# Kernel optimization log

Measured on AMD Instinct MI355X. Metric: run time of the kernel, lower is better.

Reference implementation:

```python
import numpy as np
import jax, jax.numpy as jnp
from jax import lax

D_MODEL = 2048
BATCH = 4
SEQ = 2048
DEPTH = 1

MEM_LEN = 256
NSA_HEADS = 16
NSA_GROUPS = 4
NSA_REP = NSA_HEADS // NSA_GROUPS
NSA_DK = 128
NSA_DV = 128
CMP_LEN = 32
CMP_STRIDE = 16
CMP_HIDDEN = 1024
SEL_LEN = 64
SEL_TOPK = 16
WIN = 512
WIN_QB = 128
SEL_QB = 32
RET_HEADS = 8
RET_DK = 128
RET_DV = 256
RET_CHUNK = 128
ROPE_BASE = 10000.0
X_HEADS = 4
X_DH = 128
D_FF = 4 * D_MODEL
EPS = 1e-6
NEG = -1e30
NSA_Q = NSA_HEADS * NSA_DK
NSA_KW = NSA_GROUPS * NSA_DK
NSA_VW = NSA_GROUPS * NSA_DV
NSA_GATE = NSA_HEADS * 3
RET_QK = RET_HEADS * RET_DK
RET_V = RET_HEADS * RET_DV
IN_SIZES = (NSA_Q, NSA_KW, NSA_VW, NSA_KW, NSA_VW, NSA_KW, NSA_VW, NSA_GATE,
            RET_QK, RET_QK, RET_V, RET_V, D_MODEL, D_MODEL)
IN_WIDTH = sum(IN_SIZES)


def rmsnorm(x, w):
    xf = x.astype(jnp.float32)
    y = xf * lax.rsqrt(jnp.mean(xf * xf, axis=-1, keepdims=True) + EPS)
    return (y * w.astype(jnp.float32)).astype(x.dtype)


def masked_softmax(s, mask):
    p = jax.nn.softmax(jnp.where(mask, s, NEG), axis=-1)
    return p * mask


def split_in(z):
    offs = np.cumsum(np.array(IN_SIZES))[:-1]
    return jnp.split(z, offs, axis=-1)


def nsa_compress(k, pe, w1, w2):
    B, T, G, d = k.shape
    n_cmp = (T - CMP_LEN) // CMP_STRIDE + 1
    idx = np.arange(n_cmp)[:, None] * CMP_STRIDE + np.arange(CMP_LEN)[None, :]
    blk = k[:, idx] + pe[None, None, :, None, :]
    blk = blk.transpose(0, 1, 3, 2, 4).reshape(B, n_cmp, G, CMP_LEN * d)
    return jax.nn.silu(blk @ w1) @ w2


def cmp_attention(q, kc, vc):
    T, n_cmp = q.shape[1], kc.shape[1]
    s = jnp.einsum('btgrd,bcgd->bgrtc', q, kc).astype(jnp.float32) * (NSA_DK ** -0.5)
    t = jnp.arange(T)
    end = jnp.arange(n_cmp) * CMP_STRIDE + CMP_LEN - 1
    mask = end[None, :] <= t[:, None]
    p = masked_softmax(s, mask)
    o = jnp.einsum('bgrtc,bcgd->btgrd', p.astype(vc.dtype), vc)
    return o, p


def select_blocks(p_cmp, T):
    n_cmp = p_cmp.shape[-1]
    n_sel = T // SEL_LEN
    cs = np.arange(n_cmp) * CMP_STRIDE
    js = np.arange(n_sel) * SEL_LEN
    ov = ((cs[:, None] < js[None, :] + SEL_LEN) & (cs[:, None] + CMP_LEN > js[None, :])).astype(np.float32)
    imp = jnp.einsum('bgrtc,cj->bgtj', p_cmp, jnp.asarray(ov))
    t = jnp.arange(T)
    cur = t // SEL_LEN
    j = jnp.arange(n_sel)
    forced = (j[None, :] == 0) | (j[None, :] == cur[:, None]) | (j[None, :] == cur[:, None] - 1)
    future = j[None, :] > cur[:, None]
    imp = jnp.where(forced, jnp.inf, jnp.where(future, -jnp.inf, imp))
    _, idx = lax.top_k(imp, min(SEL_TOPK, n_sel))
    return idx


def sel_attention(q, ks, vs, idx):
    B, T, G, R, d = q.shape
    dv = vs.shape[-1]
    n_sel = T // SEL_LEN
    n = idx.shape[-1]
    kb = ks.reshape(B, n_sel, SEL_LEN, G, d).transpose(0, 3, 1, 2, 4).reshape(B * G, n_sel, SEL_LEN, d)
    vb = vs.reshape(B, n_sel, SEL_LEN, G, dv).transpose(0, 3, 1, 2, 4).reshape(B * G, n_sel, SEL_LEN, dv)
    nq = T // SEL_QB
    qx = q.reshape(B, nq, SEL_QB, G, R, d).transpose(1, 0, 2, 3, 4, 5)
    ix = idx.reshape(B * G, nq, SEL_QB, n).transpose(1, 0, 2, 3)
    gather = jax.vmap(lambda tab, ii: tab[ii])

    def one(args):
        qb, ib, start = args
        kg = gather(kb, ib).reshape(B, G, SEL_QB, n * SEL_LEN, d)
        vg = gather(vb, ib).reshape(B, G, SEL_QB, n * SEL_LEN, dv)
        s = jnp.einsum('bqgrd,bgqkd->bgrqk', qb, kg).astype(jnp.float32) * (NSA_DK ** -0.5)
        tq = start + jnp.arange(SEL_QB)
        tk = (ib.reshape(B, G, SEL_QB, n)[..., None] * SEL_LEN + jnp.arange(SEL_LEN)).reshape(B, G, SEL_QB, n * SEL_LEN)
        mask = (tk <= tq[None, None, :, None])[:, :, None]
        p = masked_softmax(s, mask)
        return jnp.einsum('bgrqk,bgqkd->bqgrd', p.astype(vg.dtype), vg)

    o = lax.map(one, (qx, ix, jnp.arange(nq) * SEL_QB))
    return o.transpose(1, 0, 2, 3, 4, 5).reshape(B, T, G, R, dv)


def win_attention(q, kw, vw):
    B, T, G, R, d = q.shape
    nb = T // WIN_QB
    P = WIN // WIN_QB

    def band(x):
        xp = jnp.pad(x, ((0, 0), (WIN, 0), (0, 0), (0, 0))).reshape(B, nb + P, WIN_QB, G, x.shape[-1])
        return jnp.concatenate([xp[:, j:j + nb] for j in range(P + 1)], axis=2)

    kb, vb = band(kw), band(vw)
    qb = q.reshape(B, nb, WIN_QB, G, R, d)
    s = jnp.einsum('bnqgrd,bnkgd->bgrnqk', qb, kb).astype(jnp.float32) * (NSA_DK ** -0.5)
    blk = jnp.arange(nb)[:, None] * WIN_QB
    tq = blk + jnp.arange(WIN_QB)[None, :]
    tk = blk - WIN + jnp.arange((P + 1) * WIN_QB)[None, :]
    diff = tq[:, :, None] - tk[:, None, :]
    mask = (diff >= 0) & (diff < WIN) & (tk[:, None, :] >= 0)
    p = masked_softmax(s, mask)
    o = jnp.einsum('bgrnqk,bnkgd->bnqgrd', p.astype(vb.dtype), vb)
    return o.reshape(B, T, G, R, vw.shape[-1])


def rotary(x):
    T, d = x.shape[1], x.shape[-1]
    inv = ROPE_BASE ** (-jnp.arange(0, d, 2, dtype=jnp.float32) / d)
    ang = jnp.arange(T, dtype=jnp.float32)[:, None] * inv[None, :]
    cos, sin = jnp.cos(ang)[None, :, None, :], jnp.sin(ang)[None, :, None, :]
    xf = x.astype(jnp.float32)
    x1, x2 = xf[..., 0::2], xf[..., 1::2]
    return jnp.stack([x1 * cos - x2 * sin, x1 * sin + x2 * cos], axis=-1).reshape(xf.shape)


def retention(q, k, v, gn_w):
    B, T, H, dk = q.shape
    dv = v.shape[-1]
    C = RET_CHUNK
    nc = T // C
    qf = rotary(q)
    kf = rotary(k) * (dk ** -0.5)
    log_g = jnp.log1p(-jnp.exp2(-5.0 - jnp.arange(H, dtype=jnp.float32)))
    i = jnp.arange(C, dtype=jnp.float32)
    rel = i[:, None] - i[None, :]
    decay = jnp.where(rel >= 0, jnp.exp(log_g[:, None, None] * jnp.maximum(rel, 0.0)), 0.0)
    qc = qf.reshape(B, nc, C, H, dk)
    kc = kf.reshape(B, nc, C, H, dk)
    vc = v.astype(jnp.float32).reshape(B, nc, C, H, dv)
    s = jnp.einsum('bnchd,bnmhd->bhncm', qc, kc) * decay[:, None]
    o_intra = jnp.einsum('bhncm,bnmhe->bnche', s, vc)
    w_k = jnp.exp(log_g[:, None] * (C - 1 - i)[None, :])
    kv = jnp.einsum('bnmhd,bnmhe,hm->nbhde', kc, vc, w_k)
    g_chunk = jnp.exp(log_g * C)

    def step(state, kv_n):
        return state * g_chunk[None, :, None, None] + kv_n, state

    _, prev = lax.scan(step, jnp.zeros((B, H, dk, dv), jnp.float32), kv)
    w_q = jnp.exp(log_g[:, None] * (i + 1.0)[None, :])
    o_inter = jnp.einsum('bnchd,nbhde->bnche', qc, prev) * w_q.T[None, None, :, :, None]
    o = (o_intra + o_inter).reshape(B, T, H, dv)
    mu = jnp.mean(o, axis=-1, keepdims=True)
    var = jnp.mean(jnp.square(o - mu), axis=-1, keepdims=True)
    o = ((o - mu) * lax.rsqrt(var + EPS)).reshape(B, T, H * dv) * gn_w.astype(jnp.float32)
    return o.astype(v.dtype)


def hybrid_layer(h, mem, attn_norm_w, w_in, cmp_pe_k, cmp_w1_k, cmp_w2_k, cmp_pe_v, cmp_w1_v, cmp_w2_v,
                 w_a, ret_gn_w, w_b, w_out, x_norm_w, mem_norm_w, wq_x, wk_x, wv_x, wo_x,
                 mlp_norm_w, w_up, w_down):
    B, T, _ = h.shape
    G, R = NSA_GROUPS, NSA_REP
    n = rmsnorm(h, attn_norm_w)
    (q_n, k_c, v_c, k_s, v_s, k_w, v_w, g_nsa,
     q_r, k_r, v_r, g_r, gate_a, gate_b) = split_in(n @ w_in)
    q_n = q_n.reshape(B, T, G, R, NSA_DK)
    kv = lambda a, d: a.reshape(B, T, G, d)
    kc = nsa_compress(kv(k_c, NSA_DK), cmp_pe_k, cmp_w1_k, cmp_w2_k)
    vc = nsa_compress(kv(v_c, NSA_DV), cmp_pe_v, cmp_w1_v, cmp_w2_v)
    o_cmp, p_cmp = cmp_attention(q_n, kc, vc)
    idx = select_blocks(p_cmp, T)
    o_sel = sel_attention(q_n, kv(k_s, NSA_DK), kv(v_s, NSA_DV), idx)
    o_win = win_attention(q_n, kv(k_w, NSA_DK), kv(v_w, NSA_DV))
    g3 = jax.nn.sigmoid(g_nsa).reshape(B, T, G, R, 3)
    o_nsa = (g3[..., 0:1] * o_cmp + g3[..., 1:2] * o_sel + g3[..., 2:3] * o_win).reshape(B, T, NSA_HEADS * NSA_DV)
    o_ret = retention(q_r.reshape(B, T, RET_HEADS, RET_DK), k_r.reshape(B, T, RET_HEADS, RET_DK),
                      v_r.reshape(B, T, RET_HEADS, RET_DV), ret_gn_w)
    o_ret = jax.nn.silu(g_r) * o_ret
    merged = jax.nn.sigmoid(gate_a) * (o_nsa @ w_a) + jax.nn.sigmoid(gate_b) * (o_ret @ w_b)
    h = h + merged @ w_out
    nx = rmsnorm(h, x_norm_w)
    m = rmsnorm(mem, mem_norm_w)
    qx = (nx @ wq_x).reshape(B, T, X_HEADS, X_DH)
    kx = (m @ wk_x).reshape(B, m.shape[1], X_HEADS, X_DH)
    vx = (m @ wv_x).reshape(B, m.shape[1], X_HEADS, X_DH)
    sx = jnp.einsum('bthd,bmhd->bhtm', qx, kx).astype(jnp.float32) * (X_DH ** -0.5)
    px = jax.nn.softmax(sx, axis=-1).astype(vx.dtype)
    ox = jnp.einsum('bhtm,bmhd->bthd', px, vx).reshape(B, T, X_HEADS * X_DH)
    h = h + ox @ wo_x
    nm = rmsnorm(h, mlp_norm_w)
    h = h + jnp.square(jax.nn.relu(nm @ w_up)) @ w_down
    return h


def setup_inputs(seed: int = 0) -> dict:
    key = jax.random.key(seed)
    ks = iter(jax.random.split(key, 32))
    L = DEPTH
    f32 = jnp.float32

    def w(shape, fan_in):
        return jax.random.normal(next(ks), shape, f32) * (fan_in ** -0.5)

    def gain(shape):
        return 1.0 + 0.1 * jax.random.normal(next(ks), shape, f32)

    return {
        "x": jax.random.normal(next(ks), (BATCH, SEQ, D_MODEL), f32),
        "mem": jax.random.normal(next(ks), (BATCH, MEM_LEN, D_MODEL), f32),
        "attn_norm_w": gain((L, D_MODEL)),
        "w_in": w((L, D_MODEL, IN_WIDTH), D_MODEL),
        "cmp_pe_k": 0.02 * jax.random.normal(next(ks), (L, CMP_LEN, NSA_DK), f32),
        "cmp_w1_k": w((L, CMP_LEN * NSA_DK, CMP_HIDDEN), CMP_LEN * NSA_DK),
        "cmp_w2_k": w((L, CMP_HIDDEN, NSA_DK), CMP_HIDDEN),
        "cmp_pe_v": 0.02 * jax.random.normal(next(ks), (L, CMP_LEN, NSA_DV), f32),
        "cmp_w1_v": w((L, CMP_LEN * NSA_DV, CMP_HIDDEN), CMP_LEN * NSA_DV),
        "cmp_w2_v": w((L, CMP_HIDDEN, NSA_DV), CMP_HIDDEN),
        "w_a": w((L, NSA_HEADS * NSA_DV, D_MODEL), NSA_HEADS * NSA_DV),
        "ret_gn_w": gain((L, RET_V)),
        "w_b": w((L, RET_V, D_MODEL), RET_V),
        "w_out": w((L, D_MODEL, D_MODEL), D_MODEL),
        "x_norm_w": gain((L, D_MODEL)),
        "mem_norm_w": gain((L, D_MODEL)),
        "wq_x": w((L, D_MODEL, X_HEADS * X_DH), D_MODEL),
        "wk_x": w((L, D_MODEL, X_HEADS * X_DH), D_MODEL),
        "wv_x": w((L, D_MODEL, X_HEADS * X_DH), D_MODEL),
        "wo_x": w((L, X_HEADS * X_DH, D_MODEL), X_HEADS * X_DH),
# ... rest of the reference not shown
```

## Files before the change

kernel.hip:

```cpp
#include <hip/hip_runtime.h>
#include <hip/hip_cooperative_groups.h>
#include <cstdio>
namespace cg = cooperative_groups;

#ifndef ONE_LAUNCH
#define ONE_LAUNCH 1
#endif

#define DI __device__ __forceinline__
typedef unsigned short bfr;
using bf16x8 = __attribute__((ext_vector_type(8))) short;
using s16x4 = __attribute__((ext_vector_type(4))) short;
using f32x16 = __attribute__((ext_vector_type(16))) float;
using u32x4 = __attribute__((ext_vector_type(4))) unsigned;
#define MFMA(a, b, c) __builtin_amdgcn_mfma_f32_32x32x16_bf16((a), (b), (c), 0, 0, 0)

constexpr int DM = 2048, SEQ = 2048, NTOK = 8192;
constexpr int ZS = 15488;
constexpr int ZC_Q = 0, ZC_KC = 2048, ZC_VC = 2560, ZC_KS = 3072, ZC_VS = 3584, ZC_KW = 4096, ZC_VW = 4608,
              ZC_QR = 5120, ZC_KR = 6144, ZC_VR = 7168, ZC_GR = 9216, ZC_GA = 11264, ZC_GB = 13312, ZC_GN = 15360;
constexpr int NPHASE = 16;

constexpr int ZSP = 15616;
constexpr size_t SZ_WINT = (size_t)ZSP * 2048 * 2;
constexpr size_t SZ_ACT = (size_t)NTOK * 2048 * 2;
constexpr size_t OFF_WINT = 0;
constexpr size_t OFF_N = OFF_WINT + SZ_WINT;
constexpr size_t OFF_MERGED = OFF_WINT;
constexpr size_t OFF_ORET = OFF_N;
constexpr size_t OFF_WUPT = 0;
constexpr size_t OFF_WDOWNT = SZ_ACT;
constexpr size_t OFF_Z = OFF_N + SZ_ACT;
constexpr size_t SZ_Z = (size_t)NTOK * ZS * 2;
constexpr size_t OFF_HID = OFF_Z;
constexpr size_t OFF_H = OFF_Z + (size_t)NTOK * 8192 * 2;
constexpr size_t OFF_NX = OFF_H + (size_t)NTOK * 2048 * 4;
constexpr size_t OFF_QX = OFF_NX + SZ_ACT;
constexpr size_t OFF_OX = OFF_QX + (size_t)NTOK * 512 * 2;
static_assert(OFF_OX + (size_t)NTOK * 512 * 2 <= OFF_Z + SZ_Z, "alias overflow");
constexpr size_t OFF_ZC = OFF_Z + SZ_Z;
constexpr size_t OFF_MN = OFF_ZC + (size_t)NTOK * 2048 * 2;
constexpr size_t OFF_W1T = OFF_MN + (size_t)1024 * 2048 * 2;
constexpr size_t OFF_W2T = OFF_W1T + (size_t)2 * 1024 * 4096 * 2;
constexpr size_t OFF_WAT = OFF_W2T + (size_t)2 * 128 * 1024 * 2;
constexpr size_t OFF_WBT = OFF_WAT + (size_t)2048 * 2048 * 2;
constexpr size_t OFF_WOUTT = OFF_WBT + (size_t)2048 * 2048 * 2;
constexpr size_t OFF_WQT = OFF_WOUTT + (size_t)2048 * 2048 * 2;
constexpr size_t OFF_WKT = OFF_WQT + (size_t)512 * 2048 * 2;
constexpr size_t OFF_WVT = OFF_WKT + (size_t)512 * 2048 * 2;
constexpr size_t OFF_WOT = OFF_WVT + (size_t)512 * 2048 * 2;
constexpr size_t OFF_ROPE = OFF_WOT + (size_t)512 * 2048 * 2;
constexpr size_t OFF_HIDC = OFF_ROPE + (size_t)2048 * 64 * 8;
constexpr size_t OFF_KCVC = OFF_HIDC + (size_t)2 * 2048 * 1024 * 2;
constexpr size_t OFF_SELM = OFF_KCVC + (size_t)2 * 2048 * 128 * 2;
constexpr size_t OFF_ONSA = OFF_SELM + (size_t)16 * 2048 * 4;
constexpr size_t OFF_KX = OFF_ONSA + SZ_ACT;
constexpr size_t OFF_VX = OFF_KX + (size_t)1024 * 512 * 2;
constexpr size_t OFF_RSTAT = OFF_VX + (size_t)1024 * 512 * 2;
constexpr size_t OFF_CTR = OFF_RSTAT + (size_t)NTOK * 8 * 2 * 2 * 4;
constexpr size_t OFF_ROWSS = OFF_CTR + 256;
constexpr size_t WS_END = OFF_ROWSS + (size_t)2 * NTOK * 4;

struct Params {
  const float *x, *mem, *attn_norm_w, *w_in, *pe_k, *w1k, *w2k, *pe_v, *w1v, *w2v, *w_a, *gn_w, *w_b, *w_out, *x_norm_w,
      *mem_norm_w, *wq, *wk, *wv, *wo, *mlp_norm_w, *w_up, *w_down, *final_norm_w;
  float* out;
  char* ws;
  int ph_lo, ph_hi;
  int dbg, pad;
};

constexpr int NTHR = 512;
constexpr int SMEM_BYTES = 131072;
__device__ const float ROPE_INV[64] = {1.0f, 0.865964353f, 0.749894261f, 0.649381638f, 0.562341332f, 0.486967534f, 0.421696514f, 0.365174115f, 0.316227764f, 0.273841977f, 0.237137377f, 0.2053525f, 0.177827939f, 0.153992653f, 0.133352131f, 0.115478203f, 0.100000001f, 0.0865964293f, 0.0749894157f, 0.0649381652f, 0.0562341325f, 0.0486967526f, 0.0421696529f, 0.0365174115f, 0.0316227749f, 0.0273841973f, 0.0237137377f, 0.0205352511f, 0.0177827943f, 0.0153992651f, 0.0133352149f, 0.0115478206f, 0.00999999978f, 0.00865964312f, 0.00749894185f, 0.00649381615f, 0.00562341325f, 0.00486967526f, 0.00421696482f, 0.00365174119f, 0.00316227763f, 0.00273841969f, 0.00237137359f, 0.00205352483f, 0.00177827943f, 0.00153992651f, 0.00133352145f, 0.0011547819f, 0.00100000005f, 0.000865964335f, 0.000749894243f, 0.000649381662f, 0.000562341302f, 0.000486967532f, 0.000421696517f, 0.000365174143f, 0.000316227757f, 0.000273841957f, 0.00023713737f, 0.00020535251f, 0.00017782794f, 0.000153992645f, 0.00013335215f, 0.0001154782f};

DI unsigned pack2(float a, float b) {
  typedef float f2 __attribute__((ext_vector_type(2)));
  typedef __bf16 b2 __attribute__((ext_vector_type(2)));
  f2 v = {a, b};
  b2 r = __builtin_convertvector(v, b2);
  return __builtin_bit_cast(unsigned, r);
}
DI float bflo(unsigned u) { return __uint_as_float(u << 16); }
DI float bfhi(unsigned u) { return __uint_as_float(u & 0xffff0000u); }
DI void st_bf4(bfr* p, float a, float b, float c, float d) {
  uint2 v; v.x = pack2(a, b); v.y = pack2(c, d);
  *(uint2*)p = v;
}
DI float wave_sum(float v) {
#pragma unroll
  for (int o = 32; o > 0; o >>= 1) v += __shfl_xor(v, o);
  return v;
}
DI float sigmoidf_(float x) { return __builtin_amdgcn_rcpf(1.f + __expf(-x)); }
DI int crow(int i, int h) { return (i & 3) + 8 * (i >> 2) + 4 * h; }
DI bf16x8 pack8(const f32x16& x, int s) {
  unsigned a = pack2(x[8 * s], x[8 * s + 1]), b = pack2(x[8 * s + 2], x[8 * s + 3]), c = pack2(x[8 * s + 4], x[8 * s + 5]),
           d = pack2(x[8 * s + 6], x[8 * s + 7]);
  typedef unsigned u4 __attribute__((ext_vector_type(4)));
  u4 v = {a, b, c, d};
  return __builtin_bit_cast(bf16x8, v);
}
DI s16x4 tr_read(const bfr* p) {
  return __builtin_amdgcn_ds_read_tr16_b64_v4i16((__attribute__((address_space(3))) s16x4*)(p));
}

struct TJob { const float* src; bfr* dst; int K, N, ntn, perm; const float* kscale; };
DI TJob get_tjob(const Params& p, int j) {
  TJob t;
  char* ws = p.ws;
  switch (j) {
    case 0: t = {p.w_in, (bfr*)(ws + OFF_WINT), 2048, 15408, 122, 1, nullptr}; break;
    case 1: t = {p.wk, (bfr*)(ws + OFF_WKT), 2048, 512, 4, 0, nullptr}; break;
    case 2: t = {p.wv, (bfr*)(ws + OFF_WVT), 2048, 512, 4, 0, nullptr}; break;
    case 3: t = {p.w1k, (bfr*)(ws + OFF_W1T), 4096, 1024, 8, 0, nullptr}; break;
    case 4: t = {p.w1v, (bfr*)(ws + OFF_W1T) + (size_t)1024 * 4096, 4096, 1024, 8, 0, nullptr}; break;
    case 5: t = {p.w2k, (bfr*)(ws + OFF_W2T), 1024, 128, 1, 0, nullptr}; break;
    case 6: t = {p.w2v, (bfr*)(ws + OFF_W2T) + (size_t)128 * 1024, 1024, 128, 1, 0, nullptr}; break;
    case 7: t = {p.w_a, (bfr*)(ws + OFF_WAT), 2048, 2048, 16, 0, nullptr}; break;
    case 8: t = {p.w_b, (bfr*)(ws + OFF_WBT), 2048, 2048, 16, 0, nullptr}; break;
    case 9: t = {p.w_out, (bfr*)(ws + OFF_WOUTT), 2048, 2048, 16, 0, nullptr}; break;
    case 10: t = {p.wq, (bfr*)(ws + OFF_WQT), 2048, 512, 4, 0, p.x_norm_w}; break;
    case 11: t = {p.wo, (bfr*)(ws + OFF_WOT), 512, 2048, 16, 0, nullptr}; break;
    case 12: t = {p.w_up, (bfr*)(ws + OFF_WUPT), 2048, 8192, 64, 0, p.mlp_norm_w}; break;
    default: t = {p.w_down, (bfr*)(ws + OFF_WDOWNT), 8192, 2048, 16, 0, nullptr}; break;
  }
  return t;
}
DI int tjob_tiles(int j) {
  switch (j) {
    case 0: return 122 * 16;
    case 1: case 2: return 4 * 16;
    case 3: case 4: return 8 * 32;
    case 5: case 6: return 1 * 8;
    case 7: case 8: case 9: return 16 * 16;
    case 10: return 4 * 16;
    case 11: return 16 * 4;
    case 12: return 64 * 16;
    default: return 16 * 64;
  }
}
struct TrRegs { float4 v[8]; };
DI void tr_load(const TJob& t, int tile, TrRegs& rg, const int tid) {
  const int nkt = t.K >> 7;
  const int kt = tile % nkt, nt = tile / nkt;
  const int k0 = kt * 128, d0 = nt * 128;
  int scol0 = d0, nvalid = 128;
  if (t.perm) {
    if (d0 < 5120) scol0 = d0;
    else if (d0 < 15360) scol0 = d0 + 48;
    else { scol0 = d0 - 15360 + 5120; nvalid = (d0 == 15360) ? 48 : 0; }
  }
#pragma unroll
  for (int i = 0; i < 8; ++i) {
    const int row = i * 16 + (tid >> 5), col = (tid & 31) * 4;
    rg.v[i] = make_float4(0.f, 0.f, 0.f, 0.f);
    if (col < nvalid) rg.v[i] = *(const float4*)(t.src + (size_t)(k0 + row) * t.N + scol0 + col);
    if (t.kscale) { const float sc = t.kscale[k0 + row]; rg.v[i].x *= sc; rg.v[i].y *= sc; rg.v[i].z *= sc; rg.v[i].w *= sc; }
  }
}
DI void tr_to_lds(const TrRegs& rg, float* sm, const int tid) {
#pragma unroll
  for (int i = 0; i < 8; ++i) {
    const int row = i * 16 + (tid >> 5), col = (tid & 31) * 4;
    float* d = sm + row * 129 + col;
    d[0] = rg.v[i].x; d[1] = rg.v[i].y; d[2] = rg.v[i].z; d[3] = rg.v[i].w;
  }
}
DI void tr_store(const TJob& t, int tile, const float* sm, const int tid) {
  const int nkt = t.K >> 7;
  const int kt = tile % nkt, nt = tile / nkt;
  const int k0 = kt * 128, d0 = nt * 128;
  const int n = tid >> 2, kq = (tid & 3) * 8;
  bfr* drow = t.dst + (size_t)(d0 + n) * t.K + k0 + kq;
#pragma unroll
  for (int q = 0; q < 4; ++q) {
    const int kb = kq + 32 * q;
    const unsigned o0 = pack2(sm[(kb + 0) * 129 + n], sm[(kb + 1) * 129 + n]);
    const unsigned o1 = pack2(sm[(kb + 2) * 129 + n], sm[(kb + 3) * 129 + n]);
    const unsigned o2 = pack2(sm[(kb + 4) * 129 + n], sm[(kb + 5) * 129 + n]);
    const unsigned o3 = pack2(sm[(kb + 6) * 129 + n], sm[(kb + 7) * 129 + n]);
    *(uint4*)(drow + 32 * q) = make_uint4(o0, o1, o2, o3);
  }
}
DI void tr_decode(int it, int j_lo, int& j, int& rem) {
  j = j_lo; rem = it;
  while (rem >= tjob_tiles(j)) { rem -= tjob_tiles(j); ++j; }
}
DI void tr_run(const Params& p, int j_lo, int it0, int stride, int n_tiles, float* sm, const int tid) {
  if (it0 >= n_tiles) return;
  TrRegs rg;
  int j, rem;
  tr_decode(it0, j_lo, j, rem);
  TJob t = get_tjob(p, j);
  tr_load(t, rem, rg, tid);
  for (int it = it0; it < n_tiles; it += stride) {
    __syncthreads();
    tr_to_lds(rg, sm, tid);
    __syncthreads();
    const TJob tc = t;
    const int remc = rem;
    const int nx = it + stride;
    if (nx < n_tiles) {
      tr_decode(nx, j_lo, j, rem);
      t = get_tjob(p, j);
      tr_load(t, rem, rg, tid);
    }
    tr_store(tc, remc, sm, tid);
  }
  __syncthreads();
}

DI void rmsnorm_row(const float* xrow, const float* w, bfr* obf, float* of32, const int tid) {
// ... 643 lines not shown
      s[kt][i] = __builtin_amdgcn_exp2f(s[kt][i] - muse);
      ls += s[kt][i];
    }
  ls += __shfl_xor(ls, 32);
  const float inv = (ls > 0.f) ? 1.f / ls : 0.f;
#pragma unroll
  for (int kt = 0; kt < 4; ++kt)
#pragma unroll
    for (int i = 0; i < 16; ++i) s[kt][i] *= inv;
  float plast[16];
#pragma unroll
  for (int kt = 0; kt < 4; ++kt)
#pragma unroll
    for (int g = 0; g < 4; ++g) plast[kt * 4 + g] = __shfl_xor(s[kt][4 * g + 3], 32);
#pragma unroll
  for (int kt = 0; kt < 4; ++kt)
#pragma unroll
    for (int g = 0; g < 4; ++g) {
      const int slot = kt * 4 + g;
      const float sum4 = s[kt][4 * g] + s[kt][4 * g + 1] + s[kt][4 * g + 2] + s[kt][4 * g + 3];
      const float prevl = (slot > 0) ? plast[slot > 0 ? slot - 1 : 0] : 0.f;
      const float add = h ? plast[slot] : prevl;
      impw[(hw * 64 + ti) * 32 + 8 * kt + 2 * g + h] = sum4 + add;
    }
  bf16x8 pf[4][2];
#pragma unroll
  for (int kt = 0; kt < 4; ++kt) { pf[kt][0] = pack8(s[kt], 0); pf[kt][1] = pack8(s[kt], 1); }
#pragma unroll
  for (int i = 0; i < 4; ++i) {
    const int c = tid + 512 * i, row = c >> 4, cc = c & 15;
    reg[i] = *(const u32x4*)(vc + row * 128 + cc * 8);
  }
  __syncthreads();
#pragma unroll
  for (int i = 0; i < 4; ++i) {
    const int c = tid + 512 * i, row = c >> 4, cc = c & 15;
    *(u32x4*)(Ks + row * KP + cc * 8) = reg[i];
  }
  __syncthreads();
  f32x16 o[4];
#pragma unroll
  for (int dt = 0; dt < 4; ++dt)
#pragma unroll
    for (int i = 0; i < 16; ++i) o[dt][i] = 0.f;
  const int q4 = (lane & 15) >> 2, p4 = lane & 3, blk = (lane >> 4) & 1;
#pragma unroll
  for (int dt = 0; dt < 4; ++dt)
#pragma unroll
    for (int kt = 0; kt < 4; ++kt)
#pragma unroll
      for (int st = 0; st < 2; ++st) {
        const int key0 = 32 * kt + 16 * st + 4 * h;
        const bfr* vp = Ks + (key0 + q4) * KP + 32 * dt + 16 * blk + 4 * p4;
        const s16x4 lo = tr_read(vp);
        const s16x4 hi = tr_read(vp + 8 * KP);
        const bf16x8 vf = __builtin_shufflevector(lo, hi, 0, 1, 2, 3, 4, 5, 6, 7);
        o[dt] = MFMA(vf, pf[kt][st], o[dt]);
      }
  {
    const size_t mrow = (size_t)(b * SEQ + tq);
    const float gate = bflo(z[mrow * ZS + ZC_GN + head * 3 + 0]);
    bfr* orow = (bfr*)(ws + OFF_ONSA) + mrow * 2048 + head * 128;
#pragma unroll
    for (int dt = 0; dt < 4; ++dt)
#pragma unroll
      for (int g = 0; g < 4; ++g) {
        bfr* dst = orow + 32 * dt + 8 * g + 4 * h;
        const uint2 old = *(const uint2*)dst;
        st_bf4(dst, o[dt][4 * g] * gate + bflo(old.x), o[dt][4 * g + 1] * gate + bfhi(old.x),
               o[dt][4 * g + 2] * gate + bflo(old.y), o[dt][4 * g + 3] * gate + bfhi(old.y));
      }
  }
  {
    const int i = tid >> 3, jg = tid & 7;
    const int cur = (t0 + i) >> 6;
    float vm[4];
#pragma unroll
    for (int e = 0; e < 4; ++e) {
      const int jme = 4 * jg + e;
      const float a = impw[(0 * 64 + i) * 32 + jme] + impw[(1 * 64 + i) * 32 + jme] + impw[(2 * 64 + i) * 32 + jme] + impw[(3 * 64 + i) * 32 + jme];
      const bool forced = (jme == 0) || (jme == cur) || (jme == cur - 1);
      vm[e] = forced ? INFINITY : ((jme > cur) ? -INFINITY : a);
    }
#pragma unroll
    for (int e = 0; e < 4; ++e) impw[i * 32 + 4 * jg + e] = vm[e];
    __syncthreads();
    int rank[4] = {0, 0, 0, 0};
#pragma unroll 4
    for (int k = 0; k < 32; ++k) {
      const float vk = impw[i * 32 + k];
#pragma unroll
      for (int e = 0; e < 4; ++e) rank[e] += (vk > vm[e] || (vk == vm[e] && k < 4 * jg + e)) ? 1 : 0;
    }
    unsigned bits = 0;
#pragma unroll
    for (int e = 0; e < 4; ++e)
      if (rank[e] < 16 && 4 * jg + e <= cur) bits |= 1u << (4 * jg + e);
    bits |= (unsigned)__shfl_xor((int)bits, 1);
    bits |= (unsigned)__shfl_xor((int)bits, 2);
    bits |= (unsigned)__shfl_xor((int)bits, 4);
    if (jg == 0) ((unsigned*)(ws + OFF_SELM))[(b * 4 + grp) * SEQ + t0 + i] = bits;
  }
  __syncthreads();
}

DI int grab(unsigned* ctr, int* slot, const int tid) {
  __syncthreads();
  if (tid == 0) *slot = (int)atomicAdd(ctr, 1u);
  __syncthreads();
  return *slot;
}

DI void run_phase(const Params& p0, int ph, char* smem, int* slot, const int wave_s, const int rep) {
  char* ws = p0.ws;
  asm volatile("" : "+s"(ws));
  Params p = p0;
  p.ws = ws;
  p.dbg = rep;
  const int G = gridDim.x;
  int bid = blockIdx.x;
  int tid = wave_s * 64 + (int)__builtin_amdgcn_mbcnt_hi(~0u, __builtin_amdgcn_mbcnt_lo(~0u, 0u));
  asm volatile("" : "+s"(bid));
  asm volatile("" : "+v"(tid));
  bfr* z = (bfr*)(ws + OFF_Z);
  unsigned* ctr = (unsigned*)(ws + OFF_CTR) + rep * 8;
  switch (ph) {
    case 0: {
      if (bid == 0 && tid < 64) ((unsigned*)(ws + OFF_CTR))[tid] = 0u;
      for (int i = bid * NTHR + tid; i < 2 * NTOK; i += G * NTHR) ((float*)(ws + OFF_ROWSS))[i] = 0.f;
      int tot = 0;
      for (int j = 0; j < 3; ++j) tot += tjob_tiles(j);
      const int n_norm = 1024 + 128, n_rope = 256;
      tr_run(p, 0, bid, G, tot, (float*)smem, tid);
      for (int it = tot + bid; it < tot + n_norm + n_rope; it += G) {
        if (it < tot + n_norm) {
          const int row = (it - tot) * 8 + (tid >> 6);
          if (row < NTOK) rmsnorm_row(p.x + (size_t)row * 2048, p.attn_norm_w, (bfr*)(ws + OFF_N) + (size_t)row * 2048, nullptr, tid);
          else rmsnorm_row(p.mem + (size_t)(row - NTOK) * 2048, p.mem_norm_w, (bfr*)(ws + OFF_MN) + (size_t)(row - NTOK) * 2048, nullptr, tid);
        } else {
          const int e = (it - tot - n_norm) * 512 + tid;
          const int t = e >> 6, i = e & 63;
          const float ang = (float)t * ROPE_INV[i];
          const float kk = rintf(ang * 0.15915494309189535f);
          float rr = fmaf(-kk, 6.2831854820251465f, ang);
          rr = fmaf(-kk, -1.7484555e-7f, rr);
          const float fr = rr * 0.15915494309189535f;
          ((float2*)(ws + OFF_ROPE))[e] = make_float2(__builtin_amdgcn_cosf(fr), __builtin_amdgcn_sinf(fr));
        }
      }
    } break;
    case 1: {
      {
        bfr* zcb = (bfr*)(ws + OFF_ZC);
        const float2* rope = (const float2*)(ws + OFF_ROPE);
        auto epi4 = [&](int m, int n, float a, float b, float c, float d) {
          bfr* dst = z + (size_t)m * ZS + n;
          const int t = m & 2047;
          if (n >= ZC_KC && n < ZC_KS) {
            const float* pe = (n < ZC_VC) ? p.pe_k : p.pe_v;
            const int dd = n & 127;
            const float4 plo = *(const float4*)(pe + (t & 15) * 128 + dd);
            const float4 phi = *(const float4*)(pe + (16 + (t & 15)) * 128 + dd);
            st_bf4(zcb + (size_t)m * 2048 + (n - ZC_KC), a + plo.x, b + plo.y, c + plo.z, d + plo.w);
            st_bf4(zcb + (size_t)m * 2048 + 1024 + (n - ZC_KC), a + phi.x, b + phi.y, c + phi.z, d + phi.w);
          } else if (n >= ZC_QR && n < ZC_VR) {
            const int i0 = (n & 127) >> 1;
            const float2 c0 = rope[t * 64 + i0], c1 = rope[t * 64 + i0 + 1];
            float o0 = a * c0.x - b * c0.y, o1 = a * c0.y + b * c0.x;
            float o2 = c * c1.x - d * c1.y, o3 = c * c1.y + d * c1.x;
            if (n >= ZC_KR) { const float sc = 0.08838834764831845f; o0 *= sc; o1 *= sc; o2 *= sc; o3 *= sc; }
            st_bf4(dst, o0, o1, o2, o3);
          } else if (n >= ZC_GR && n < ZC_GA) {
            st_bf4(dst, a * sigmoidf_(a), b * sigmoidf_(b), c * sigmoidf_(c), d * sigmoidf_(d));
          } else {
            st_bf4(dst, sigmoidf_(a), sigmoidf_(b), sigmoidf_(c), sigmoidf_(d));
          }
        };
        gemm8_phase(smem, (const bfr*)(ws + OFF_N), (const bfr*)(ws + OFF_WINT), 2048, 32 * 61, G, bid, tid,
          [&](const f32x4 (&acc)[2][2][4][2], int m0, int n0, int wr, int wc, int fr, int fq) {
            epi8_foreach(acc, m0, n0, wr, wc, fr, fq, [&](int m, int n, const f32x4& v0, const f32x4& v1) {
              if (n >= ZS) return;
              const bool plain = (n < ZC_KC) || (n >= ZC_KS && n < ZC_QR) || (n >= ZC_VR && n < ZC_GR);
              if (plain) st_bf8(z + (size_t)m * ZS + n, v0, v1);
              else { epi4(m, n, v0[0], v0[1], v0[2], v0[3]); epi4(m, n + 4, v1[0], v1[1], v1[2], v1[3]); }
            });
          });
      }
      {
        const int nunits = 32 * 61;
        const int nlong = (nunits % G == 0) ? 0 : nunits % G;
        const int nshort = G - nlong;
        const int sb_ = bid - nlong;
        if (sb_ >= 0) {
          for (int u = sb_; u < 32; u += nshort) {
            f32x16 acc[1][4];
            acc_zero<1>(acc);
            const int which = u >> 4, mt = (u & 15) >> 2, nt = u & 3;
            const int m0 = mt * 256, n0 = nt * 128;
            PlainPtr af{(const bfr*)(ws + OFF_MN) + (size_t)m0 * 2048, 2048};
            PlainPtr bf{(const bfr*)(ws + (which ? OFF_WVT : OFF_WKT)) + (size_t)n0 * 2048, 2048};
            gemm_main<1>(acc, af, bf, 32, smem, tid);
            bfr* dstb = (bfr*)(ws + (which ? OFF_VX : OFF_KX));
            gemm_epi<1>(acc, m0, n0, tid, [&](int m, int n, float a, float b, float c, float d) { st_bf4(dstb + (size_t)m * 512 + n, a, b, c, d); });
          }
          int tot2 = 0;
          for (int j = 3; j < 12; ++j) tot2 += tjob_tiles(j);
          tr_run(p, 3, sb_, nshort, tot2, (float*)smem, tid);
        }
      }
    } break;
    case 2: {
      for (int it = grab(ctr + 0, slot, tid); it < 64; it = grab(ctr + 0, slot, tid)) {
        const int which = it >> 5, mt = (it & 31) >> 2, nt = it & 3;
        const int m0 = mt * 256, n0 = nt * 256;
        f32x16 acc[2][4];
        acc_zero<2>(acc);
        struct GatherA {
          const bfr* base; int m0;
          DI int rowoff(int row) const {
            const int R = m0 + row;
            const int bb = R >> 9, g = (R >> 7) & 3;
            int c = R & 127; c = c > 126 ? 126 : c;
            return (bb * SEQ + c * 16) * 2048 + g * 128;
          }
          DI int koff(int kk) const { const int l = kk >> 7; return l * 2048 + ((l >> 4) << 10) + (kk & 127); }
        };
        GatherA af{(const bfr*)(ws + OFF_ZC) + which * 512, m0};
        PlainPtr bf{(const bfr*)(ws + OFF_W1T) + (size_t)which * 1024 * 4096 + (size_t)n0 * 4096, 4096};
        gemm_main<2>(acc, af, bf, 64, smem, tid);
        bfr* hid = (bfr*)(ws + OFF_HIDC) + (size_t)which * 2048 * 1024;
        gemm_epi<2>(acc, m0, n0, tid, [&](int m, int n, float a, float b, float c, float d) {
          st_bf4(hid + (size_t)m * 1024 + n, a * sigmoidf_(a), b * sigmoidf_(b), c * sigmoidf_(c), d * sigmoidf_(d));
        });
      }
      for (int it = grab(ctr + 1, slot, tid); it < 1024; it = grab(ctr + 1, slot, tid)) {
        if (it < 512) attn_item<MODE_RET>(p, it, smem, tid);
        else attn_item<MODE_WIN>(p, it - 512, smem, tid);
      }
    } break;
    case 3: {
      for (int it = bid; it < 16 + NTOK / 2; it += G) {
        if (it >= 16) { ret_finish_row(p, (it - 16) * 2 + (tid >> 8), tid & 255); continue; }
        const int which = it >> 3, mt = it & 7;
        const int m0 = mt * 256;
        f32x16 acc[1][4];
        acc_zero<1>(acc);
        PlainPtr af{(const bfr*)(ws + OFF_HIDC) + (size_t)which * 2048 * 1024 + (size_t)m0 * 1024, 1024};
        PlainPtr bf{(const bfr*)(ws + OFF_W2T) + (size_t)which * 128 * 1024, 1024};
        gemm_main<1>(acc, af, bf, 16, smem, tid);
        bfr* dstb = (bfr*)(ws + OFF_KCVC) + (size_t)which * 2048 * 128;
        gemm_epi<1>(acc, m0, 0, tid, [&](int m, int n, float a, float b, float c, float d) { st_bf4(dstb + (size_t)m * 128 + n, a, b, c, d); });
      }
    } break;
    case 4: {
      for (int it = bid; it < 512; it += G) cmp_item(p, it, smem, tid);
    } break;
    case 5: {
      for (int it = grab(ctr + 2, slot, tid); it < 512; it = grab(ctr + 2, slot, tid)) attn_item<MODE_SEL>(p, it, smem, tid);
    } break;
    case 6: {
      bfr* mg = (bfr*)(ws + OFF_MERGED);
      gemm8_phase(smem, (const bfr*)(ws + OFF_ONSA), (const bfr*)(ws + OFF_WAT), 2048, 32 * 8, G, bid, tid,
        [&](const f32x4 (&acc)[2][2][4][2], int m0, int n0, int wr, int wc, int fr, int fq) {
          epi8_foreach(acc, m0, n0, wr, wc, fr, fq, [&](int m, int n, const f32x4& v0, const f32x4& v1) {
            const u32x4 ga = *(const u32x4*)(z + (size_t)m * ZS + ZC_GA + n);
            f32x4 a0 = {bflo(ga[0]) * v0[0], bfhi(ga[0]) * v0[1], bflo(ga[1]) * v0[2], bfhi(ga[1]) * v0[3]};
            f32x4 a1 = {bflo(ga[2]) * v1[0], bfhi(ga[2]) * v1[1], bflo(ga[3]) * v1[2], bfhi(ga[3]) * v1[3]};
            st_bf8(mg + (size_t)m * 2048 + n, a0, a1);
          });
        });
      gemm8_phase(smem, (const bfr*)(ws + OFF_ORET), (const bfr*)(ws + OFF_WBT), 2048, 32 * 8, G, bid, tid,
        [&](const f32x4 (&acc)[2][2][4][2], int m0, int n0, int wr, int wc, int fr, int fq) {
          epi8_foreach(acc, m0, n0, wr, wc, fr, fq, [&](int m, int n, const f32x4& v0, const f32x4& v1) {
            const u32x4 gb = *(const u32x4*)(z + (size_t)m * ZS + ZC_GB + n);
            bfr* dst = mg + (size_t)m * 2048 + n;
            const u32x4 old = *(const u32x4*)dst;
            f32x4 a0 = {bflo(old[0]) + bflo(gb[0]) * v0[0], bfhi(old[0]) + bfhi(gb[0]) * v0[1], bflo(old[1]) + bflo(gb[1]) * v0[2], bfhi(old[1]) + bfhi(gb[1]) * v0[3]};
            f32x4 a1 = {bflo(old[2]) + bflo(gb[2]) * v1[0], bfhi(old[2]) + bfhi(gb[2]) * v1[1], bflo(old[3]) + bflo(gb[3]) * v1[2], bfhi(old[3]) + bfhi(gb[3]) * v1[3]};
            st_bf8(dst, a0, a1);
          });
        });
    } break;
    case 7: {
      gemm8_phase(smem, (const bfr*)(ws + OFF_MERGED), (const bfr*)(ws + OFF_WOUTT), 2048, 32 * 8, G, bid, tid,
        [&](const f32x4 (&acc)[2][2][4][2], int m0, int n0, int wr, int wc, int fr, int fq) {
          epi8_resid(acc, m0, n0, wr, wc, fr, fq, p.x, (float*)(ws + OFF_H), (bfr*)(ws + OFF_NX), (float*)(ws + OFF_ROWSS));
        });
    } break;
    case 8: case 12: break;
    case 9: {
      const int ng = (G > 128) ? 128 : G;
      if (G > 128) { if (bid >= 128) tr_run(p, 12, bid - 128, G - 128, tjob_tiles(12), (float*)smem, tid); }
      else tr_run(p, 12, bid, G, tjob_tiles(12), (float*)smem, tid);
      if (bid < ng)
      for (int v = bid; v < 32 * 4; v += ng) {
        int mt, nt;
        map_tile32(v, mt, nt);
        const int m0 = mt * 256, n0 = nt * 128;
        f32x16 acc[1][4];
        acc_zero<1>(acc);
        PlainPtr af{(const bfr*)(ws + OFF_NX) + (size_t)m0 * 2048, 2048};
        PlainPtr bf{(const bfr*)(ws + OFF_WQT) + (size_t)n0 * 2048, 2048};
        gemm_main<1>(acc, af, bf, 32, smem, tid);
        bfr* qx = (bfr*)(ws + OFF_QX);
        const float* rss = (const float*)(ws + OFF_ROWSS);
        gemm_epi<1>(acc, m0, n0, tid, [&](int m, int n, float a, float b, float c, float d) {
          const float rs = rsqrtf(rss[m] * (1.f / 2048.f) + 1e-6f);
          st_bf4(qx + (size_t)m * 512 + n, a * rs, b * rs, c * rs, d * rs);
        });
      }
    } break;
    case 10: {
      const int ng = (G > 128) ? 128 : G;
      if (G > 128) { if (bid >= 128) tr_run(p, 13, bid - 128, G - 128, tjob_tiles(13), (float*)smem, tid); }
      else tr_run(p, 13, bid, G, tjob_tiles(13), (float*)smem, tid);
      if (bid < ng)
        for (int it = bid; it < 128; it += ng) attn_item<MODE_X>(p, it, smem, tid);
    } break;
    case 11: {
      gemm8_phase(smem, (const bfr*)(ws + OFF_OX), (const bfr*)(ws + OFF_WOT), 512, 32 * 8, G, bid, tid,
        [&](const f32x4 (&acc)[2][2][4][2], int m0, int n0, int wr, int wc, int fr, int fq) {
          epi8_resid(acc, m0, n0, wr, wc, fr, fq, (const float*)(ws + OFF_H), (float*)(ws + OFF_H), (bfr*)(ws + OFF_NX), (float*)(ws + OFF_ROWSS) + NTOK);
        });
    } break;
    case 13: {
      bfr* hid = (bfr*)(ws + OFF_HID);
      const float* rss = (const float*)(ws + OFF_ROWSS) + NTOK;
      gemm8_phase(smem, (const bfr*)(ws + OFF_NX), (const bfr*)(ws + OFF_WUPT), 2048, 32 * 32, G, bid, tid,
        [&](const f32x4 (&acc)[2][2][4][2], int m0, int n0, int wr, int wc, int fr, int fq) {
          epi8_foreach(acc, m0, n0, wr, wc, fr, fq, [&](int m, int n, const f32x4& v0, const f32x4& v1) {
            const float rs = rsqrtf(rss[m] * (1.f / 2048.f) + 1e-6f);
            f32x4 a0, a1;
#pragma unroll
            for (int j = 0; j < 4; ++j) { const float t0 = fmaxf(v0[j], 0.f) * rs, t1 = fmaxf(v1[j], 0.f) * rs; a0[j] = t0 * t0; a1[j] = t1 * t1; }
            st_bf8(hid + (size_t)m * 8192 + n, a0, a1);
          });
        });
    } break;
    case 14: {
      const float* hbuf = (const float*)(ws + OFF_H);
      gemm8_phase(smem, (const bfr*)(ws + OFF_HID), (const bfr*)(ws + OFF_WDOWNT), 8192, 32 * 8, G, bid, tid,
        [&](const f32x4 (&acc)[2][2][4][2], int m0, int n0, int wr, int wc, int fr, int fq) {
          epi8_foreach(acc, m0, n0, wr, wc, fr, fq, [&](int m, int n, const f32x4& v0, const f32x4& v1) {
            const float* sp = hbuf + (size_t)m * 2048 + n;
            const f32x4 x0 = *(const f32x4*)sp, x1 = *(const f32x4*)(sp + 4);
            float* dp = p.out + (size_t)m * 2048 + n;
            *(f32x4*)dp = x0 + v0; *(f32x4*)(dp + 4) = x1 + v1;
          });
        });
    } break;
    case 15: {
      for (int it = bid; it < 1024; it += G) {
        const int row = it * 8 + (tid >> 6);
        rmsnorm_row(p.out + (size_t)row * 2048, p.final_norm_w, nullptr, p.out + (size_t)row * 2048, tid);
      }
    } break;
    default: break;
  }
}

DI void fast_grid_barrier(unsigned* ctr, const unsigned target) {
  asm volatile("s_waitcnt vmcnt(0)" ::: "memory");
  __syncthreads();
  if (threadIdx.x == 0) {
    __builtin_amdgcn_fence(__ATOMIC_RELEASE, "agent");
    asm volatile("s_waitcnt vmcnt(0)" ::: "memory");
    __hip_atomic_fetch_add(ctr, 1u, __ATOMIC_RELAXED, __HIP_MEMORY_SCOPE_AGENT);
    unsigned sp = 0;
    while (__hip_atomic_load(ctr, __ATOMIC_RELAXED, __HIP_MEMORY_SCOPE_AGENT) < target) {
      __builtin_amdgcn_s_sleep(1);
      if (++sp > (1u << 22)) break;
    }
    __builtin_amdgcn_fence(__ATOMIC_ACQUIRE, "agent");
    asm volatile("s_waitcnt vmcnt(0)" ::: "memory");
  }
  __syncthreads();
}

__global__ void __launch_bounds__(512, 2) mega(Params p) {
  extern __shared__ __attribute__((aligned(1024))) char smem[];
  __shared__ int slot;
  cg::grid_group grid = cg::this_grid();
  const int wave_s = __builtin_amdgcn_readfirstlane((int)(threadIdx.x >> 6));
  unsigned nbar = 0;
  for (int ph = p.ph_lo; ph < p.ph_hi; ++ph) {
    if (ph == 8 || ph == 12) continue;
    run_phase(p, ph, smem, &slot, wave_s, 0);
#ifdef PROBE_PH
    if (ph == PROBE_PH)
      for (int rep = 1; rep <= PROBE_N; ++rep) { grid.sync(); run_phase(p, ph, smem, &slot, wave_s, rep); }
#endif
    if (ph + 1 < p.ph_hi) {
      if (ph == p.ph_lo) grid.sync();
      else { ++nbar; fast_grid_barrier((unsigned*)(p.ws + OFF_CTR) + 48, nbar * gridDim.x); }
    }
  }
}

extern "C" void kernel_launch(void* const* d_in, const int* in_sizes, int n_in, void* d_out, int out_size, void* d_ws,
                              size_t ws_size, hipStream_t stream) {
  static int grid_blocks = 0;
  if (!grid_blocks) {
    int dev = 0, cus = 0, per_cu = 0;
    (void)hipGetDevice(&dev);
    (void)hipDeviceGetAttribute(&cus, hipDeviceAttributeMultiprocessorCount, dev);
    (void)hipFuncSetAttribute((const void*)mega, hipFuncAttributeMaxDynamicSharedMemorySize, SMEM_BYTES);
    (void)hipOccupancyMaxActiveBlocksPerMultiprocessor(&per_cu, mega, NTHR, SMEM_BYTES);
    if (per_cu < 1) per_cu = 1;
    if (per_cu > 1) per_cu = 1;
    grid_blocks = cus * per_cu;
    grid_blocks &= ~7;
    if (ws_size < WS_END || n_in != 24) { fprintf(stderr, "kernel_launch: ws %zu < %zu or n_in %d\n", ws_size, (size_t)WS_END, n_in); grid_blocks = -1; }
  }
  if (grid_blocks < 0) return;
  Params p{};
  const float** pp = (const float**)&p;
  for (int i = 0; i < 24; ++i) pp[i] = (const float*)d_in[i];
  p.out = (float*)d_out;
  p.ws = (char*)d_ws;
#if ONE_LAUNCH
  p.ph_lo = 0; p.ph_hi = NPHASE;
  void* args[] = {&p};
  hipError_t e = hipLaunchCooperativeKernel((void*)mega, dim3(grid_blocks), dim3(NTHR), args, SMEM_BYTES, stream);
  if (e != hipSuccess) fprintf(stderr, "cooperative launch failed: %s (grid %d)\n", hipGetErrorString(e), grid_blocks);
#else
  for (int ph = 0; ph < NPHASE; ++ph) {
    p.ph_lo = ph; p.ph_hi = ph + 1;
    hipLaunchKernelGGL(mega, dim3(grid_blocks), dim3(NTHR), SMEM_BYTES, stream, p);
  }
#endif
}
```

Measured before the change: 2.202 ms.

## Specialize projection epilogue per tile region, dynamic transpose scheduling, memset-based barrier

The phase-1 GEMM epilogue now picks its branch once per output tile from n0 rather than per 4-element group. It uses vectorized loads for the positional-encoding and rope tables. The weight-transpose jobs in phases 9 and 10 move after the attention work and are handed out dynamically through atomic counters, so idle blocks can pick them up instead of being statically assigned. The first grid.sync is replaced by the fast counter barrier on a dedicated counter that the host zeroes with a memset before each launch; this adds a small memset call and relies on the counters being correctly reset.

```diff
diff --git a/kernel.hip b/kernel.hip
--- a/kernel.hip
+++ b/kernel.hip
@@ -58,7 +58,8 @@
 constexpr size_t OFF_VX = OFF_KX + (size_t)1024 * 512 * 2;
 constexpr size_t OFF_RSTAT = OFF_VX + (size_t)1024 * 512 * 2;
 constexpr size_t OFF_CTR = OFF_RSTAT + (size_t)NTOK * 8 * 2 * 2 * 4;
-constexpr size_t OFF_ROWSS = OFF_CTR + 256;
+constexpr size_t OFF_BAR = OFF_CTR + 256;
+constexpr size_t OFF_ROWSS = OFF_BAR + 256;
 constexpr size_t WS_END = OFF_ROWSS + (size_t)2 * NTOK * 4;
 
 struct Params {
@@ -1008,38 +1009,51 @@
     case 1: {
       {
         bfr* zcb = (bfr*)(ws + OFF_ZC);
-        const float2* rope = (const float2*)(ws + OFF_ROPE);
-        auto epi4 = [&](int m, int n, float a, float b, float c, float d) {
-          bfr* dst = z + (size_t)m * ZS + n;
-          const int t = m & 2047;
-          if (n >= ZC_KC && n < ZC_KS) {
-            const float* pe = (n < ZC_VC) ? p.pe_k : p.pe_v;
-            const int dd = n & 127;
-            const float4 plo = *(const float4*)(pe + (t & 15) * 128 + dd);
-            const float4 phi = *(const float4*)(pe + (16 + (t & 15)) * 128 + dd);
-            st_bf4(zcb + (size_t)m * 2048 + (n - ZC_KC), a + plo.x, b + plo.y, c + plo.z, d + plo.w);
-            st_bf4(zcb + (size_t)m * 2048 + 1024 + (n - ZC_KC), a + phi.x, b + phi.y, c + phi.z, d + phi.w);
-          } else if (n >= ZC_QR && n < ZC_VR) {
-            const int i0 = (n & 127) >> 1;
-            const float2 c0 = rope[t * 64 + i0], c1 = rope[t * 64 + i0 + 1];
-            float o0 = a * c0.x - b * c0.y, o1 = a * c0.y + b * c0.x;
-            float o2 = c * c1.x - d * c1.y, o3 = c * c1.y + d * c1.x;
-            if (n >= ZC_KR) { const float sc = 0.08838834764831845f; o0 *= sc; o1 *= sc; o2 *= sc; o3 *= sc; }
-            st_bf4(dst, o0, o1, o2, o3);
-          } else if (n >= ZC_GR && n < ZC_GA) {
-            st_bf4(dst, a * sigmoidf_(a), b * sigmoidf_(b), c * sigmoidf_(c), d * sigmoidf_(d));
-          } else {
-            st_bf4(dst, sigmoidf_(a), sigmoidf_(b), sigmoidf_(c), sigmoidf_(d));
-          }
-        };
+        const float* rope = (const float*)(ws + OFF_ROPE);
         gemm8_phase(smem, (const bfr*)(ws + OFF_N), (const bfr*)(ws + OFF_WINT), 2048, 32 * 61, G, bid, tid,
           [&](const f32x4 (&acc)[2][2][4][2], int m0, int n0, int wr, int wc, int fr, int fq) {
-            epi8_foreach(acc, m0, n0, wr, wc, fr, fq, [&](int m, int n, const f32x4& v0, const f32x4& v1) {
-              if (n >= ZS) return;
-              const bool plain = (n < ZC_KC) || (n >= ZC_KS && n < ZC_QR) || (n >= ZC_VR && n < ZC_GR);
-              if (plain) st_bf8(z + (size_t)m * ZS + n, v0, v1);
-              else { epi4(m, n, v0[0], v0[1], v0[2], v0[3]); epi4(m, n + 4, v1[0], v1[1], v1[2], v1[3]); }
-            });
+            if (n0 < ZC_KC || (n0 >= ZC_KS && n0 < ZC_QR) || (n0 >= ZC_VR && n0 < ZC_GR)) {
+              epi8_foreach(acc, m0, n0, wr, wc, fr, fq, [&](int m, int n, const f32x4& v0, const f32x4& v1) { st_bf8(z + (size_t)m * ZS + n, v0, v1); });
+            } else if (n0 < ZC_KS) {
+              const float* pe = (n0 < ZC_VC) ? p.pe_k : p.pe_v;
+              epi8_foreach(acc, m0, n0, wr, wc, fr, fq, [&](int m, int n, const f32x4& v0, const f32x4& v1) {
+                const int t = m & 2047, dd = n & 127;
+                const float* pl = pe + (t & 15) * 128 + dd;
+                const float* ph_ = pl + 16 * 128;
+                const f32x4 l0 = *(const f32x4*)pl, l1 = *(const f32x4*)(pl + 4), h0 = *(const f32x4*)ph_, h1 = *(const f32x4*)(ph_ + 4);
+                bfr* d = zcb + (size_t)m * 2048 + (n - ZC_KC);
+                st_bf8(d, v0 + l0, v1 + l1);
+                st_bf8(d + 1024, v0 + h0, v1 + h1);
+              });
+            } else if (n0 < ZC_VR) {
+              const float sc = (n0 >= ZC_KR) ? 0.08838834764831845f : 1.f;
+              epi8_foreach(acc, m0, n0, wr, wc, fr, fq, [&](int m, int n, const f32x4& v0, const f32x4& v1) {
+                const int t = m & 2047, i0 = (n & 127) >> 1;
+                const float* rp = rope + (size_t)(t * 64 + i0) * 2;
+                const f32x4 c01 = *(const f32x4*)rp, c23 = *(const f32x4*)(rp + 4);
+                f32x4 a0, a1;
+                a0[0] = (v0[0] * c01[0] - v0[1] * c01[1]) * sc; a0[1] = (v0[0] * c01[1] + v0[1] * c01[0]) * sc;
+                a0[2] = (v0[2] * c01[2] - v0[3] * c01[3]) * sc; a0[3] = (v0[2] * c01[3] + v0[3] * c01[2]) * sc;
+                a1[0] = (v1[0] * c23[0] - v1[1] * c23[1]) * sc; a1[1] = (v1[0] * c23[1] + v1[1] * c23[0]) * sc;
+                a1[2] = (v1[2] * c23[2] - v1[3] * c23[3]) * sc; a1[3] = (v1[2] * c23[3] + v1[3] * c23[2]) * sc;
+                st_bf8(z + (size_t)m * ZS + n, a0, a1);
+              });
+            } else if (n0 < ZC_GA) {
+              epi8_foreach(acc, m0, n0, wr, wc, fr, fq, [&](int m, int n, const f32x4& v0, const f32x4& v1) {
+                f32x4 a0, a1;
+#pragma unroll
+                for (int j = 0; j < 4; ++j) { a0[j] = v0[j] * sigmoidf_(v0[j]); a1[j] = v1[j] * sigmoidf_(v1[j]); }
+                st_bf8(z + (size_t)m * ZS + n, a0, a1);
+              });
+            } else {
+              epi8_foreach(acc, m0, n0, wr, wc, fr, fq, [&](int m, int n, const f32x4& v0, const f32x4& v1) {
+                if (n >= ZS) return;
+                f32x4 a0, a1;
+#pragma unroll
+                for (int j = 0; j < 4; ++j) { a0[j] = sigmoidf_(v0[j]); a1[j] = sigmoidf_(v1[j]); }
+                st_bf8(z + (size_t)m * ZS + n, a0, a1);
+              });
+            }
           });
       }
       {
@@ -1146,8 +1160,6 @@
     case 8: case 12: break;
     case 9: {
       const int ng = (G > 128) ? 128 : G;
-      if (G > 128) { if (bid >= 128) tr_run(p, 12, bid - 128, G - 128, tjob_tiles(12), (float*)smem, tid); }
-      else tr_run(p, 12, bid, G, tjob_tiles(12), (float*)smem, tid);
       if (bid < ng)
       for (int v = bid; v < 32 * 4; v += ng) {
         int mt, nt;
@@ -1165,13 +1177,21 @@
           st_bf4(qx + (size_t)m * 512 + n, a * rs, b * rs, c * rs, d * rs);
         });
       }
+      {
+        const int nt12 = tjob_tiles(12);
+        for (int c = grab(ctr + 3, slot, tid); c * 8 < nt12; c = grab(ctr + 3, slot, tid))
+          tr_run(p, 12, c * 8, 1, (c * 8 + 8 < nt12) ? c * 8 + 8 : nt12, (float*)smem, tid);
+      }
     } break;
     case 10: {
       const int ng = (G > 128) ? 128 : G;
-      if (G > 128) { if (bid >= 128) tr_run(p, 13, bid - 128, G - 128, tjob_tiles(13), (float*)smem, tid); }
-      else tr_run(p, 13, bid, G, tjob_tiles(13), (float*)smem, tid);
       if (bid < ng)
         for (int it = bid; it < 128; it += ng) attn_item<MODE_X>(p, it, smem, tid);
+      {
+        const int nt13 = tjob_tiles(13);
+        for (int c = grab(ctr + 4, slot, tid); c * 8 < nt13; c = grab(ctr + 4, slot, tid))
+          tr_run(p, 13, c * 8, 1, (c * 8 + 8 < nt13) ? c * 8 + 8 : nt13, (float*)smem, tid);
+      }
     } break;
     case 11: {
       gemm8_phase(smem, (const bfr*)(ws + OFF_OX), (const bfr*)(ws + OFF_WOT), 512, 32 * 8, G, bid, tid,
@@ -1247,8 +1267,8 @@
       for (int rep = 1; rep <= PROBE_N; ++rep) { grid.sync(); run_phase(p, ph, smem, &slot, wave_s, rep); }
 #endif
     if (ph + 1 < p.ph_hi) {
-      if (ph == p.ph_lo) grid.sync();
-      else { ++nbar; fast_grid_barrier((unsigned*)(p.ws + OFF_CTR) + 48, nbar * gridDim.x); }
+      if (p.dbg == 12345) grid.sync();
+      ++nbar; fast_grid_barrier((unsigned*)(p.ws + OFF_BAR), nbar * gridDim.x);
     }
   }
 }
@@ -1276,6 +1296,7 @@
   p.ws = (char*)d_ws;
 #if ONE_LAUNCH
   p.ph_lo = 0; p.ph_hi = NPHASE;
+  (void)hipMemsetAsync((char*)d_ws + OFF_BAR, 0, 256, stream);
   void* args[] = {&p};
   hipError_t e = hipLaunchCooperativeKernel((void*)mega, dim3(grid_blocks), dim3(NTHR), args, SMEM_BYTES, stream);
   if (e != hipSuccess) fprintf(stderr, "cooperative launch failed: %s (grid %d)\n", hipGetErrorString(e), grid_blocks);
```

Result: faster. 2.121 ms (-3.6%).
